# Optimization experiments

Hardware: AMD Instinct MI355X
Metric: run time of the kernel (lower is better)

The kernel has to match this reference:

```python
"""Hybrid autoregressive decoder trunk: 4 macaron layers with interleaved + parallel causal token mixers.

Even layers: short gated convolution (LFM2 style) and Conformer convolution module run as parallel
channel groups behind one combined input projection and one output projection.
Odd layers: LongNet-style dilated sliding-window attention with ALiBi, three dilation branches
(window, dilation) = (128,1), (512,4), (2048,16) merged per head by their softmax denominators.
Every layer: x += 1/2 FFN1(norm x); x += mixer(norm x); x += 1/2 FFN2(norm x); final RMSNorm.

Input  x: (BATCH, SEQ, D_MODEL) float32.
Output  : (BATCH, SEQ, D_MODEL).
"""
import math
import jax, jax.numpy as jnp
from jax import lax
import numpy as np

D_MODEL = 1024
BATCH = 2
SEQ = 8192
DEPTH = 4

N_EVEN = (DEPTH + 1) // 2
N_ODD = DEPTH // 2
D_FF = 2816
RMS_EPS = 1e-6
LN_EPS = 1e-5
SC_WIDTH = D_MODEL // 2
SC_KERNEL = 3
CM_WIDTH = D_MODEL // 2
CM_KERNEL = 31
IN_AB = 3 * SC_WIDTH + 2 * CM_WIDTH
N_HEADS = 16
HEAD_DIM = D_MODEL // N_HEADS
ATTN_WIDTH = N_HEADS * HEAD_DIM
DILATED_BRANCHES = ((128, 1), (512, 4), (2048, 16))
ATTN_BLOCK = 128
NEG_INF = -1e30


def rms_norm(x, g):
    xf = x.astype(jnp.float32)
    y = xf * lax.rsqrt(jnp.mean(xf * xf, axis=-1, keepdims=True) + RMS_EPS)
    return (y * g.astype(jnp.float32)).astype(x.dtype)


def layer_norm(x, g, b):
    xf = x.astype(jnp.float32)
    mu = jnp.mean(xf, axis=-1, keepdims=True)
    xc = xf - mu
    y = xc * lax.rsqrt(jnp.mean(xc * xc, axis=-1, keepdims=True) + LN_EPS)
    return (y * g.astype(jnp.float32) + b.astype(jnp.float32)).astype(x.dtype)


def swiglu_ffn(x, w_gate_up, w_down):
    gate, up = jnp.split(x @ w_gate_up, 2, axis=-1)
    return (jax.nn.silu(gate) * up) @ w_down


def causal_depthwise_conv(x, w):
    k_len, ch = w.shape
    return lax.conv_general_dilated(
        x, w[:, None, :].astype(x.dtype), window_strides=(1,), padding=[(k_len - 1, 0)],
        dimension_numbers=('NWC', 'WIO', 'NWC'), feature_group_count=ch)


def conv_mixers(h, w_in, a_kernel, b_kernel, b_bias, b_ln_g, b_ln_b, w_out):
    z = h @ w_in
    a_b, a_c, a_x, b_val, b_gate = jnp.split(
        z, [SC_WIDTH, 2 * SC_WIDTH, 3 * SC_WIDTH, 3 * SC_WIDTH + CM_WIDTH], axis=-1)
    y_a = a_b * causal_depthwise_conv(a_c * a_x, a_kernel)
    u = b_val * jax.nn.sigmoid(b_gate)
    u = causal_depthwise_conv(u, b_kernel) + b_bias.astype(u.dtype)
    y_b = jax.nn.silu(layer_norm(u, b_ln_g, b_ln_b))
    return jnp.concatenate([y_a, y_b], axis=-1) @ w_out


def alibi_slopes(n_heads):
    return np.array([2.0 ** (-8.0 * (i + 1) / n_heads) for i in range(n_heads)], dtype=np.float32)


def dilated_branch(q, k, v, slopes, window, dil):
    """Causal attention of each query t over keys t, t-dil, ..., t-window (strided gather).
    q, k, v: (B, S, H, Dh). Returns normalised output (B, S, H, Dh) f32 and log-denominator (B, S, H)."""
    bsz, seq, n_h, d_h = q.shape
    span = window // dil
    assert span <= ATTN_BLOCK
    n_sub = seq // dil
    n_pad = -(-n_sub // ATTN_BLOCK) * ATTN_BLOCK
    n_blk = n_pad // ATTN_BLOCK

    def to_blocks(t):
        t = t.reshape(bsz, n_sub, dil, n_h, d_h).transpose(0, 2, 1, 3, 4)
        t = jnp.pad(t, ((0, 0), (0, 0), (0, n_pad - n_sub), (0, 0), (0, 0)))
        return t.reshape(bsz, dil, n_blk, ATTN_BLOCK, n_h, d_h)

    def with_prev(t):
        prev = jnp.pad(t, ((0, 0), (0, 0), (1, 0), (0, 0), (0, 0), (0, 0)))[:, :, :-1]
        return jnp.concatenate([prev, t], axis=3)

    qb = to_blocks(q.astype(jnp.float32)) * (1.0 / math.sqrt(d_h))
    kk = with_prev(to_blocks(k.astype(jnp.float32)))
    vv = with_prev(to_blocks(v.astype(jnp.float32)))

    scores = jnp.einsum('brnqhd,brnkhd->brnhqk', qb, kk)
    q_pos = jnp.arange(ATTN_BLOCK) + ATTN_BLOCK
    k_pos = jnp.arange(2 * ATTN_BLOCK)
    rel = q_pos[:, None] - k_pos[None, :]
    key_abs = jnp.arange(n_blk)[:, None] * ATTN_BLOCK - ATTN_BLOCK + k_pos[None, :]
    valid = ((rel >= 0) & (rel <= span))[None] & (key_abs >= 0)[:, None, :]
    bias = -slopes[:, None, None] * (dil * rel).astype(jnp.float32)[None]
    scores = jnp.where(valid[None, None, :, None], scores + bias, NEG_INF)
    lse = jax.nn.logsumexp(scores, axis=-1)
    p = jnp.exp(scores - lse[..., None])
    out = jnp.einsum('brnhqk,brnkhd->brnqhd', p, vv)

    out = out.reshape(bsz, dil, n_pad, n_h, d_h)[:, :, :n_sub]
    out = out.transpose(0, 2, 1, 3, 4).reshape(bsz, seq, n_h, d_h)
    lse = lse.transpose(0, 1, 2, 4, 3).reshape(bsz, dil, n_pad, n_h)[:, :, :n_sub]
    lse = lse.transpose(0, 2, 1, 3).reshape(bsz, seq, n_h)
    return out, lse


def dilated_attention(h, w_qkv, w_o):
    bsz, seq, _ = h.shape
    qkv = (h @ w_qkv).reshape(bsz, seq, 3, N_HEADS, HEAD_DIM)
    q, k, v = qkv[:, :, 0], qkv[:, :, 1], qkv[:, :, 2]
    slopes = jnp.asarray(alibi_slopes(N_HEADS))
    branches = [dilated_branch(q, k, v, slopes, w, d) for (w, d) in DILATED_BRANCHES]
    outs = jnp.stack([o for o, _ in branches], axis=0)
    lses = jnp.stack([l for _, l in branches], axis=0)
    alpha = jax.nn.softmax(lses, axis=0)
    o = jnp.einsum('gbsh,gbshd->bshd', alpha, outs)
    return o.reshape(bsz, seq, ATTN_WIDTH).astype(h.dtype) @ w_o


def setup_inputs(seed: int = 0) -> dict:
    key = jax.random.key(seed)
    ks = jax.random.split(key, 24)
    f32 = jnp.float32

    def dense(k, shape, fan_in):
        return jax.random.normal(k, shape, f32) * (fan_in ** -0.5)

    def gain(k, shape):
        return 1.0 + 0.01 * jax.random.normal(k, shape, f32)

    def small(k, shape):
        return 0.02 * jax.random.normal(k, shape, f32)

    return {
        'x': jax.random.normal(ks[0], (BATCH, SEQ, D_MODEL), f32),
        'ffn1_norm': gain(ks[1], (DEPTH, D_MODEL)),
        'ffn1_w_gate_up': dense(ks[2], (DEPTH, D_MODEL, 2 * D_FF), D_MODEL),
        'ffn1_w_down': dense(ks[3], (DEPTH, D_FF, D_MODEL), D_FF),
        'mix_norm': gain(ks[4], (DEPTH, D_MODEL)),
        'ffn2_norm': gain(ks[5], (DEPTH, D_MODEL)),
        'ffn2_w_gate_up': dense(ks[6], (DEPTH, D_MODEL, 2 * D_FF), D_MODEL),
        'ffn2_w_down': dense(ks[7], (DEPTH, D_FF, D_MODEL), D_FF),
        'conv_w_in': dense(ks[8], (N_EVEN, D_MODEL, IN_AB), D_MODEL),
        'conv_a_kernel': dense(ks[9], (N_EVEN, SC_KERNEL, SC_WIDTH), SC_KERNEL),
        'conv_b_kernel': dense(ks[10], (N_EVEN, CM_KERNEL, CM_WIDTH), CM_KERNEL),
        'conv_b_bias': small(ks[11], (N_EVEN, CM_WIDTH)),
        'conv_b_ln_gain': gain(ks[12], (N_EVEN, CM_WIDTH)),
        'conv_b_ln_bias': small(ks[13], (N_EVEN, CM_WIDTH)),
        'conv_w_out': dense(ks[14], (N_EVEN, SC_WIDTH + CM_WIDTH, D_MODEL), SC_WIDTH + CM_WIDTH),
        'attn_w_qkv': dense(ks[15], (N_ODD, D_MODEL, 3 * ATTN_WIDTH), D_MODEL),
        'attn_w_o': dense(ks[16], (N_ODD, ATTN_WIDTH, D_MODEL), ATTN_WIDTH),
        'final_norm': gain(ks[17], (D_MODEL,)),
    }


def reference(x, ffn1_norm, ffn1_w_gate_up, ffn1_w_down, mix_norm, ffn2_norm, ffn2_w_gate_up,
              ffn2_w_down, conv_w_in, conv_a_kernel, conv_b_kernel, conv_b_bias, conv_b_ln_gain,
              conv_b_ln_bias, conv_w_out, attn_w_qkv, attn_w_o, final_norm):
    for layer in range(DEPTH):
        x = x + 0.5 * swiglu_ffn(rms_norm(x, ffn1_norm[layer]), ffn1_w_gate_up[layer], ffn1_w_down[layer])
        h = rms_norm(x, mix_norm[layer])
        i = layer // 2
        if layer % 2 == 0:
            x = x + conv_mixers(h, conv_w_in[i], conv_a_kernel[i], conv_b_kernel[i], conv_b_bias[i],
                                conv_b_ln_gain[i], conv_b_ln_bias[i], conv_w_out[i])
        else:
            x = x + dilated_attention(h, attn_w_qkv[i], attn_w_o[i])
        x = x + 0.5 * swiglu_ffn(rms_norm(x, ffn2_norm[layer]), ffn2_w_gate_up[layer], ffn2_w_down[layer])
    return rms_norm(x, final_norm)
```

## Files before the change

### kernel.hip

```cpp
#include <hip/hip_runtime.h>
#include <hip/hip_cooperative_groups.h>
#include <cstdio>
#include <cstdint>
namespace cg = cooperative_groups;
namespace pg8 {
#define PG8_LAS __attribute__((address_space(3)))
typedef unsigned short bf16_t;
typedef short bf16x8 __attribute__((ext_vector_type(8)));
typedef float f32x4 __attribute__((ext_vector_type(4)));
typedef unsigned u32x4 __attribute__((ext_vector_type(4)));
constexpr int BM = 256, BK = 64, HALF = 128, HTB = HALF * BK * 2  , STAGE_BYTES = 8 * HTB, NXCD = 8, WGM = 8;

__host__ __device__ __forceinline__ int lds_byte(int r, int c) { const int st = (r >> 4) * 2 + (c >> 5), rr = r & 15, cc = c & 31, ob = rr * 64 + cc * 2; return st * 1024 + (ob ^ (((ob >> 9) & 1) << 5)); }
__host__ __device__ __forceinline__ void stage_rc(int b, int& R, int& C) { const int st = b / 1024, sb = b % 1024, swz = sb ^ (((sb >> 9) & 1) << 5); R = (st >> 1) * 16 + swz / 64; C = (st & 1) * 32 + (swz % 64) / 2; }
__host__ __device__ __forceinline__ int perm32(int rho) { const int n = rho >> 4, i = rho & 15; return 8 * (i >> 2) + 4 * n + (i & 3); }

struct Unit { int pm, pn; };
struct Gemm { const bf16_t* A; const bf16_t* Bt; int M, N, K; };

struct StaticOrder {
    int nM, nN, nwg, G, c;
    __host__ __device__ void init(int M, int N, int G_, int c_) { nM = M / BM; nN = N / BM; nwg = nM * nN; G = G_; c = c_; }
    __host__ __device__ bool next(int i, Unit& u) const {
        const long L = (long)i * G + c; if (L >= nwg) return false;
// ... 130 lines not shown
        PG8_STAGE(PG8_SB(1, 0), cB + kstep, voffB); PG8_STAGE(PG8_SA(1, 0), cA + kstep, voffA); PG8_STAGE(PG8_SB(1, 1), cB + hstep + kstep, voffB);
        PG8_WAIT_V(6); PG8_BAR;
    }
    for (;;) {
        const bool has_next = S.next(ui + 1, nxt);
        const char* nA = has_next ? (const char*)g.A + (size_t)nxt.pm * tstep : cA; const char* nB = has_next ? (const char*)g.Bt + (size_t)nxt.pn * tstep : cB;
        for (int t = 0; t < nt; t += 2) {
            const bool last = (t == nt - 2);
            const char* a1 = cA + (size_t)(t + 1) * kstep;
            const char* a2 = last ? nA : cA + (size_t)(t + 2) * kstep; const char* b2 = last ? nB : cB + (size_t)(t + 2) * kstep;
            const char* a3 = a2 + kstep; const char* b3 = b2 + kstep;
            if (last && has_next) S.a_ready(nxt);
            if constexpr (SP2) {
            PG8_LDB(B0, 0, 0); PG8_LDB(B1, 0, 1); PG8_SCHED; PG8_LDA(At, 0, 0); PG8_STAGE(PG8_SA(1, 1), a1 + hstep, voffA);
            PG8_WAIT_V(8); PG8_WAIT_L(0); PG8_BAR; PG8_MMA(0, 0, At, B0); PG8_MMA(0, 1, At, B1); PG8_BAR; PG8_SCHED;
            PG8_LDA(At, 0, 1); PG8_STAGE(PG8_SB(0, 0), b2, voffB); PG8_STAGE(PG8_SB(0, 1), b2 + hstep, voffB); PG8_STAGE(PG8_SA(0, 0), a2, voffA);
            PG8_WAIT_V(8); PG8_WAIT_L(0); PG8_BAR; PG8_MMA(1, 0, At, B0); PG8_MMA(1, 1, At, B1); PG8_BAR; PG8_SCHED;
            PG8_LDB(B0, 1, 0); PG8_LDB(B1, 1, 1); PG8_SCHED; PG8_LDA(At, 1, 0); PG8_STAGE(PG8_SA(0, 1), a2 + hstep, voffA);
            PG8_WAIT_V(8); PG8_WAIT_L(0); PG8_BAR; PG8_MMA(0, 0, At, B0); PG8_MMA(0, 1, At, B1); PG8_BAR; PG8_SCHED;
            PG8_LDA(At, 1, 1); PG8_STAGE(PG8_SB(1, 0), b3, voffB); PG8_STAGE(PG8_SB(1, 1), b3 + hstep, voffB); PG8_STAGE(PG8_SA(1, 0), a3, voffA);
            PG8_WAIT_V(8); PG8_WAIT_L(0); PG8_BAR; PG8_MMA(1, 0, At, B0); PG8_MMA(1, 1, At, B1); PG8_BAR; PG8_SCHED;
            } else {
            PG8_LDB(B0, 0, 0); PG8_SCHED; PG8_LDA(At, 0, 0); PG8_STAGE(PG8_SA(1, 1), a1 + hstep, voffA);
            PG8_WAIT_L(8); PG8_BAR; PG8_WAIT_L(0); PG8_MMA(0, 0, At, B0); PG8_BAR; PG8_SCHED;
            PG8_LDB(B1, 0, 1); PG8_STAGE(PG8_SB(0, 0), b2, voffB);
            PG8_BAR; PG8_WAIT_L(0); PG8_MMA(0, 1, At, B1); PG8_BAR;
            PG8_LDA(At, 0, 1); PG8_STAGE(PG8_SA(0, 0), a2, voffA);
            PG8_BAR; PG8_WAIT_L(0); PG8_MMA(1, 0, At, B0); PG8_BAR; PG8_SCHED;
            PG8_STAGE(PG8_SB(0, 1), b2 + hstep, voffB);
            PG8_WAIT_V(6); PG8_BAR; PG8_MMA(1, 1, At, B1); PG8_BAR;
            PG8_LDB(B0, 1, 0); PG8_SCHED; PG8_LDA(At, 1, 0); PG8_STAGE(PG8_SA(0, 1), a2 + hstep, voffA);
            PG8_WAIT_L(8); PG8_BAR; PG8_WAIT_L(0); PG8_MMA(0, 0, At, B0); PG8_BAR; PG8_SCHED;
            PG8_LDB(B1, 1, 1); PG8_STAGE(PG8_SB(1, 0), b3, voffB);
            PG8_BAR; PG8_WAIT_L(0); PG8_MMA(0, 1, At, B1); PG8_BAR;
            PG8_LDA(At, 1, 1); PG8_STAGE(PG8_SA(1, 0), a3, voffA);
            PG8_BAR; PG8_WAIT_L(0); PG8_MMA(1, 0, At, B0); PG8_BAR; PG8_SCHED;
            PG8_STAGE(PG8_SB(1, 1), b3 + hstep, voffB);
            PG8_WAIT_V(6); PG8_BAR; PG8_MMA(1, 1, At, B1); PG8_BAR;
            }
        }
        if constexpr (ALIGN_EPI) { if (wr == 0) PG8_BAR; }
        if constexpr (!Epi::AFTER_DRAIN) { E(acc, cur, wr, wc, fr, fq); S.done(cur); }
        if (!has_next) break;
#pragma unroll
        for (int a = 0; a < 2; ++a)
#pragma unroll
            for (int b = 0; b < 2; ++b)
#pragma unroll
                for (int m = 0; m < 4; ++m)
#pragma unroll
                    for (int n = 0; n < 2; ++n) acc[a][b][m][n] = (f32x4){0.f, 0.f, 0.f, 0.f};
        cur = nxt; cA = nA; cB = nB; ++ui;
        if constexpr (ALIGN_EPI) { if (wr == 1) PG8_BAR; }
    }
    PG8_WAIT_V(0);
    if constexpr (!ALIGN_EPI) { if (wr == 0) PG8_BAR; }
    PG8_BAR;
    if constexpr (Epi::AFTER_DRAIN) { E.fused(acc, cur, wr, wc, fr, fq, lds, wid, lane); S.done(cur); }
#undef PG8_SA
#undef PG8_SB
#undef PG8_STAGE
#undef PG8_LDA
#undef PG8_LDB
#undef PG8_MMA
#undef PG8_WAIT_V
#undef PG8_WAIT_L
#undef PG8_BAR
#undef PG8_SCHED
}
}

#ifndef MK_N_LAUNCHES
#define MK_N_LAUNCHES 1
#endif
constexpr int NWAVES = 8;
constexpr int BATCH = 2, SEQ = 8192, D = 1024, FF = 2816, M = BATCH * SEQ, DEPTH = 4;
constexpr int NIN_CONV = 2560, NQKV = 3072, NHEAD = 16;
constexpr size_t MiB = 1u << 20;
constexpr size_t WS_CTL = 0, CTL_ZERO_BYTES = 2 * MiB;
constexpr size_t WS_SS = 64 * 1024;
constexpr size_t WS_LSE = 2 * MiB;
constexpr size_t WS_W = 8 * MiB, W_STRIDE = 44 * MiB;
constexpr size_t WS_XB = 96 * MiB;
constexpr size_t WS_ACT = 128 * MiB;
constexpr size_t WS_OG = 224 * MiB;
constexpr size_t WS_MG = 320 * MiB;
constexpr size_t WS_END = 352 * MiB;
constexpr size_t OW_GU1 = 0, OW_D1 = OW_GU1 + (size_t)2 * FF * D, OW_MI = OW_D1 + (size_t)D * FF, OW_MO = OW_MI + (size_t)NQKV * D, OW_GU2 = OW_MO + (size_t)D * D, OW_D2 = OW_GU2 + (size_t)2 * FF * D, OW_END = OW_D2 + (size_t)D * FF;
static_assert(OW_END * 2 <= W_STRIDE, "weight buffer");
constexpr int LDS_BYTES = 147456;
constexpr int CW_BAR = 4096;
constexpr int MISC_OFF = 131072 + 320;

#define LAS __attribute__((address_space(3)))
typedef unsigned short bf16;
typedef unsigned v4u __attribute__((ext_vector_type(4)));
typedef unsigned v2u __attribute__((ext_vector_type(2)));
typedef float f32x4 __attribute__((ext_vector_type(4)));
typedef short bf16x8 __attribute__((ext_vector_type(8)));
typedef short s16x4 __attribute__((ext_vector_type(4)));
#define LDS_WAIT() asm volatile("s_waitcnt lgkmcnt(0)" ::: "memory")
__device__ __forceinline__ unsigned pk2(float lo, float hi) { return pg8::cvt_pk_bf16(lo, hi); }
__device__ __forceinline__ int opq(int x) { asm volatile("" : "+v"(x)); return x; }
__device__ __forceinline__ float bf_lo(unsigned u) { return __uint_as_float(u << 16); }
__device__ __forceinline__ float bf_hi(unsigned u) { return __uint_as_float(u & 0xffff0000u); }
__device__ __forceinline__ float wave_sum(float v) {
#pragma unroll
    for (int o = 1; o < 64; o <<= 1) v += __shfl_xor(v, o);
    return v;
}

__device__ __forceinline__ void cvt_item(const float* __restrict__ W, int K, int N, bf16* WT, int dst_row0, int k0, int n0, const float* __restrict__ g, float cs, LAS float* scr, int lane) {
    float wv[32];
#pragma unroll
    for (int i = 0; i < 32; ++i) { const int kk = 2 * i + (lane >> 5); wv[i] = W[(size_t)(k0 + kk) * N + n0 + (lane & 31)]; }
#pragma unroll
    for (int i = 0; i < 32; ++i) { const int kk = 2 * i + (lane >> 5); const float gk = g ? g[k0 + kk] * cs : cs; scr[kk * 33 + (lane & 31)] = wv[i] * gk; }
    LDS_WAIT(); asm volatile("" ::: "memory");
    const int c = lane & 7;
#pragma unroll
    for (int j = 0; j < 4; ++j) { const int n = (lane >> 3) + 8 * j; const LAS float* s = scr + (8 * c) * 33 + n;
        v4u o; o.x = pk2(s[0 * 33], s[1 * 33]); o.y = pk2(s[2 * 33], s[3 * 33]); o.z = pk2(s[4 * 33], s[5 * 33]); o.w = pk2(s[6 * 33], s[7 * 33]);
        *(v4u*)(WT + (size_t)(dst_row0 + n) * K + k0 + 8 * c) = o; }
    LDS_WAIT(); asm volatile("" ::: "memory");
}
struct LayerW { const float *gu1, *d1, *mi, *mo, *gu2, *d2, *g1, *gm, *g2; int even; };
__device__ __forceinline__ void convert_layer(const LayerW& w, bf16* WB, int part, LAS unsigned char* lds, int gw, int NGW, int wave, int lane) {
    LAS float* scr = (LAS float*)(lds + wave * 16384);
    const int nmi = w.even ? NIN_CONV : NQKV;
    const int I_GU = (D / 64) * (2 * FF / 32), I_D = (FF / 64) * (D / 32), I_MI = (D / 64) * (nmi / 32), I_MO = (D / 64) * (D / 32);
    const int NITEMS = part == 0 ? I_GU + I_D : I_GU + I_D + I_MI + I_MO;
    for (int it = gw; it < NITEMS; it += NGW) {
        int r = it;
        if (r < I_GU) { const int nblk = 2 * FF / 32, kb = r / nblk, nb = r % nblk, n0 = nb * 32;
            const int j0 = n0 < FF ? n0 : n0 - FF; const int dst = (j0 >> 7) * 256 + (n0 < FF ? 0 : 128) + (j0 & 127);
            cvt_item(part ? w.gu2 : w.gu1, D, 2 * FF, WB + (part ? OW_GU2 : OW_GU1), dst, kb * 64, n0, part ? w.g2 : w.g1, 1.0f, scr, lane); continue; }
        r -= I_GU;
        if (r < I_D) { const int nblk = D / 32, kb = r / nblk, nb = r % nblk;
            cvt_item(part ? w.d2 : w.d1, FF, D, WB + (part ? OW_D2 : OW_D1), nb * 32, kb * 64, nb * 32, nullptr, 1.0f, scr, lane); continue; }
        r -= I_D;
        if (r < I_MI) { const int nblk = nmi / 32, kb = r / nblk, nb = r % nblk, n0 = nb * 32;
            const float cs = (!w.even && n0 < D) ? 0.125f * 1.4426950408889634f : 1.0f;
            cvt_item(w.mi, D, nmi, WB + OW_MI, n0, kb * 64, n0, w.gm, cs, scr, lane); continue; }
        r -= I_MI;
        { const int nblk = D / 32, kb = r / nblk, nb = r % nblk; cvt_item(w.mo, D, D, WB + OW_MO, nb * 32, kb * 64, nb * 32, nullptr, 1.0f, scr, lane); }
    }
}

constexpr int KP = 144;
constexpr int ATT_K = 0, ATT_V = 272 * KP;
__device__ __forceinline__ void attn_phase(LAS unsigned char* lds, const bf16* __restrict__ QKV, bf16* OG, float* LSE, int G, int vcu) {
    const int tid = opq(threadIdx.x), lane = tid & 63, wid = __builtin_amdgcn_readfirstlane(tid >> 6), fr = lane & 15, fq = lane >> 4;
    const unsigned z1 = (unsigned)opq(0); const v4u zero4 = (v4u){z1, z1, z1, z1};
    for (int i = tid; i < 2 * 144; i += 512) { const int which = i / 144, c = i % 144; *(LAS v4u*)(lds + (which ? ATT_V : ATT_K) + 256 * KP + c * 16) = zero4; }
    f32x4 relf[9];
#pragma unroll
    for (int j = 0; j < 9; ++j)
#pragma unroll
        for (int r = 0; r < 4; ++r) { const int rel = 128 + fr - 16 * j - 4 * fq - r; relf[j][r] = (rel >= 0 && rel <= 128) ? (float)rel : 1e30f; }
    const int total = 3 * BATCH * NHEAD * 64;
    const int per = (total + G - 1) / G, u_beg = vcu * per, u_end = (u_beg + per < total) ? u_beg + per : total;
    v4u kreg[4], vreg[4];
#define ATT_DECODE(u) const int g_ = (u) >> 11, rem_ = (u) & 2047, b_ = rem_ >> 10, h_ = (rem_ >> 6) & 15, rb_ = rem_ & 63, sh_ = 2 * g_, nl_ = 6 - sh_, r_ = rb_ >> nl_, n_ = rb_ & ((1 << nl_) - 1)
#define ATT_PREFETCH(u) do { ATT_DECODE(u); _Pragma("unroll") for (int i = 0; i < 4; ++i) { const int idx = tid + 512 * i, k = idx >> 3, ch = idx & 7; const int j = 128 * (n_ - 1) + k; \
        if (j >= 0) { const bf16* src = QKV + ((size_t)(b_ * SEQ + (j << sh_) + r_)) * NQKV + D + h_ * 64 + ch * 8; kreg[i] = *(const v4u*)src; vreg[i] = *(const v4u*)(src + D); } \
        else { kreg[i] = zero4; vreg[i] = zero4; } } } while (0)
    if (u_beg < u_end) ATT_PREFETCH(u_beg);
    for (int u = u_beg; u < u_end; ++u) {
        __syncthreads();
#pragma unroll
        for (int i = 0; i < 4; ++i) { const int idx = tid + 512 * i, k = idx >> 3, ch = idx & 7; *(LAS v4u*)(lds + ATT_K + k * KP + ch * 16) = kreg[i]; *(LAS v4u*)(lds + ATT_V + k * KP + ch * 16) = vreg[i]; }
        __syncthreads();
        ATT_DECODE(u);
        const int dil = 1 << sh_;
        const size_t qrow = (size_t)(b_ * SEQ + ((128 * n_ + 16 * wid + fr) << sh_) + r_);
        const bf16* qp = QKV + qrow * NQKV + h_ * 64 + fq * 8;
        const bf16x8 qf0 = *(const bf16x8*)qp, qf1 = *(const bf16x8*)(qp + 32);
        if (u + 1 < u_end) ATT_PREFETCH(u + 1);
        const float ncb = -__builtin_amdgcn_exp2f(-0.5f * (float)(h_ + 1)) * (float)dil * 1.4426950408889634f;
        f32x4 s[9];
        const LAS unsigned char* kb = lds + ATT_K + (16 * wid + fr) * KP + fq * 16;
        float mx = -3.0e38f;
#pragma unroll
        for (int j = 0; j < 9; ++j) { const bf16x8 k0 = *(const LAS bf16x8*)(kb + j * 16 * KP), k1 = *(const LAS bf16x8*)(kb + j * 16 * KP + 64);
            f32x4 a = relf[j] * ncb;
            a = __builtin_amdgcn_mfma_f32_16x16x32_bf16(k0, qf0, a, 0, 0, 0); a = __builtin_amdgcn_mfma_f32_16x16x32_bf16(k1, qf1, a, 0, 0, 0);
            if (n_ == 0 && wid + j < 8) a = (f32x4){-1e30f, -1e30f, -1e30f, -1e30f};
            s[j] = a; mx = fmaxf(fmaxf(mx, fmaxf(a[0], a[1])), fmaxf(a[2], a[3])); }
        mx = fmaxf(mx, __shfl_xor(mx, 16)); mx = fmaxf(mx, __shfl_xor(mx, 32));
        float l = 0.f;
#pragma unroll
        for (int j = 0; j < 9; ++j)
#pragma unroll
            for (int r = 0; r < 4; ++r) { const float p = __builtin_amdgcn_exp2f(s[j][r] - mx); s[j][r] = p; l += p; }
        l += __shfl_xor(l, 16); l += __shfl_xor(l, 32);
        f32x4 o[4];
#pragma unroll
        for (int dt = 0; dt < 4; ++dt) o[dt] = (f32x4){0.f, 0.f, 0.f, 0.f};
        const LAS unsigned char* vb = lds + ATT_V + (16 * wid + 4 * fq + (fr >> 2)) * KP + (fr & 3) * 8;
#pragma unroll
        for (int gk = 0; gk < 5; ++gk) {
            v4u pw; pw.x = pk2(s[2 * gk][0], s[2 * gk][1]); pw.y = pk2(s[2 * gk][2], s[2 * gk][3]);
            if (gk < 4) { pw.z = pk2(s[(2 * gk + 1) % 9][0], s[(2 * gk + 1) % 9][1]); pw.w = pk2(s[(2 * gk + 1) % 9][2], s[(2 * gk + 1) % 9][3]); } else { pw.z = 0u; pw.w = 0u; }
            const bf16x8 pb = __builtin_bit_cast(bf16x8, pw);
#pragma unroll
            for (int dt = 0; dt < 4; ++dt) {
                const s16x4 lo = __builtin_bit_cast(s16x4, __builtin_amdgcn_ds_read_tr16_b64_v4i16((LAS s16x4*)(vb + gk * 32 * KP + dt * 32)));
                const s16x4 hi = __builtin_bit_cast(s16x4, __builtin_amdgcn_ds_read_tr16_b64_v4i16((LAS s16x4*)(vb + gk * 32 * KP + 16 * KP + dt * 32)));
                const bf16x8 vf = (bf16x8){lo[0], lo[1], lo[2], lo[3], hi[0], hi[1], hi[2], hi[3]};
                o[dt] = __builtin_amdgcn_mfma_f32_16x16x32_bf16(vf, pb, o[dt], 0, 0, 0);
            }
        }
        const float il = __builtin_amdgcn_rcpf(l);
        bf16* op = OG + (size_t)g_ * M * D + qrow * D + h_ * 64 + 4 * fq;
#pragma unroll
        for (int dt = 0; dt < 4; ++dt) { v2u w; w.x = pk2(o[dt][0] * il, o[dt][1] * il); w.y = pk2(o[dt][2] * il, o[dt][3] * il); *(v2u*)(op + dt * 16) = w; }
        if (fq == 0) LSE[(size_t)g_ * M * NHEAD + qrow * NHEAD + h_] = mx + __builtin_amdgcn_logf(l);
    }
#undef ATT_DECODE
#undef ATT_PREFETCH
}
__device__ __forceinline__ void merge_phase(const bf16* __restrict__ OG, const float* __restrict__ LSE, bf16* MG, int G, int bid) {
    const size_t nth = (size_t)G * 512;
    const int tid = opq(threadIdx.x);
    for (size_t idx = (size_t)bid * 512 + tid; idx < (size_t)M * 128; idx += nth) {
        const size_t row = idx >> 7; const int c = (int)(idx & 127), h = c >> 3;
        const float l0 = LSE[row * NHEAD + h], l1 = LSE[(size_t)M * NHEAD + row * NHEAD + h], l2 = LSE[(size_t)2 * M * NHEAD + row * NHEAD + h];
        const float mx = fmaxf(l0, fmaxf(l1, l2));
        float w0 = __builtin_amdgcn_exp2f(l0 - mx), w1 = __builtin_amdgcn_exp2f(l1 - mx), w2 = __builtin_amdgcn_exp2f(l2 - mx);
        const float inv = __builtin_amdgcn_rcpf(w0 + w1 + w2); w0 *= inv; w1 *= inv; w2 *= inv;
        const v4u a = *(const v4u*)(OG + row * D + c * 8), b = *(const v4u*)(OG + (size_t)M * D + row * D + c * 8), cc = *(const v4u*)(OG + (size_t)2 * M * D + row * D + c * 8);
        v4u o;
#pragma unroll
        for (int i = 0; i < 4; ++i) o[i] = pk2(w0 * bf_lo(a[i]) + w1 * bf_lo(b[i]) + w2 * bf_lo(cc[i]), w0 * bf_hi(a[i]) + w1 * bf_hi(b[i]) + w2 * bf_hi(cc[i]));
        *(v4u*)(MG + row * D + c * 8) = o;
    }
}

__device__ __forceinline__ float sigmoidf_(float x) { return __builtin_amdgcn_rcpf(1.0f + __builtin_amdgcn_exp2f(x * -1.4426950408889634f)); }
__device__ __forceinline__ void conv_phase(LAS unsigned char* lds, const bf16* __restrict__ Z, bf16* CAT, const float* __restrict__ wa, const float* __restrict__ wb, const float* __restrict__ bias,
                                           const float* __restrict__ lng, const float* __restrict__ lnb, int G, int vcu) {
    const int tid = opq(threadIdx.x), lane = tid & 63, wid = __builtin_amdgcn_readfirstlane(tid >> 6), cp = tid & 255, th = tid >> 8;
    LAS float* red = (LAS float*)(lds + 62 * 1024);
    const unsigned z1 = (unsigned)opq(0); const v4u zero4 = (v4u){z1, z1, z1, z1};
    float w0[31], w1[31];
#pragma unroll
    for (int k = 0; k < 31; ++k) { const v2u w = *(const v2u*)(wb + k * 512 + 2 * cp); w0[k] = __uint_as_float(w.x); w1[k] = __uint_as_float(w.y); }
    for (int unit = vcu; unit < M / 32; unit += G) {
        const int row0 = unit * 32, s0 = row0 & (SEQ - 1);
        __syncthreads();
#pragma unroll 1
        for (int hb = 0; hb < 2; ++hb) { v4u bv[4], bg[4];
#pragma unroll
          for (int i = 0; i < 4; ++i) { const int it = tid + 512 * (4 * hb + i), lr = it >> 6, ch = it & 63; bv[i] = zero4; bg[i] = zero4;
              if (it < 62 * 64 && s0 - 30 + lr >= 0) { const bf16* zp = Z + (size_t)(row0 - 30 + lr) * NIN_CONV + 1536 + ch * 8; bv[i] = *(const v4u*)zp; bg[i] = *(const v4u*)(zp + 512); } }
#pragma unroll
          for (int i = 0; i < 4; ++i) { const int it = tid + 512 * (4 * hb + i), lr = it >> 6, ch = it & 63; v4u o;
#pragma unroll
              for (int e = 0; e < 4; ++e) o[e] = pk2(bf_lo(bv[i][e]) * sigmoidf_(bf_lo(bg[i][e])), bf_hi(bv[i][e]) * sigmoidf_(bf_hi(bg[i][e])));
              if (it < 62 * 64) *(LAS v4u*)(lds + lr * 1024 + ch * 16) = o; } }
        __syncthreads();
        float acc[16][2];
        { const v2u b = *(const v2u*)(bias + 2 * cp); const float b0 = __uint_as_float(b.x), b1 = __uint_as_float(b.y);
#pragma unroll
          for (int t = 0; t < 16; ++t) { acc[t][0] = b0; acc[t][1] = b1; } }
        const LAS unsigned char* up = lds + (th * 16) * 1024 + cp * 4;
#pragma unroll
        for (int j = 0; j < 46; ++j) { const unsigned uu = *(const LAS unsigned*)(up + j * 1024); const float ul = bf_lo(uu), uh = bf_hi(uu);
#pragma unroll
            for (int t = 0; t < 16; ++t) { const int k = j - t; if (k >= 0 && k < 31) { acc[t][0] += w0[k] * ul; acc[t][1] += w1[k] * uh; } } }
#pragma unroll
        for (int t = 0; t < 16; ++t) { const float s1 = wave_sum(acc[t][0] + acc[t][1]), s2 = wave_sum(acc[t][0] * acc[t][0] + acc[t][1] * acc[t][1]);
            if (lane == 0) { red[(wid * 16 + t) * 2] = s1; red[(wid * 16 + t) * 2 + 1] = s2; } }
        __syncthreads();
        { const float g0 = lng[2 * cp], g1 = lng[2 * cp + 1], c0 = lnb[2 * cp], c1 = lnb[2 * cp + 1];
#pragma unroll
          for (int t = 0; t < 16; ++t) { float s1 = 0.f, s2 = 0.f;
#pragma unroll
              for (int w = 0; w < 4; ++w) { s1 += red[((th * 4 + w) * 16 + t) * 2]; s2 += red[((th * 4 + w) * 16 + t) * 2 + 1]; }
              const float mean = s1 * (1.0f / 512.0f), var = fmaxf(s2 * (1.0f / 512.0f) - mean * mean, 0.f), rstd = __builtin_amdgcn_rsqf(var + 1e-5f);
              const float y0 = (acc[t][0] - mean) * rstd * g0 + c0, y1 = (acc[t][1] - mean) * rstd * g1 + c1;
              *(unsigned*)(CAT + (size_t)(row0 + th * 16 + t) * D + 512 + 2 * cp) = pk2(y0 * sigmoidf_(y0), y1 * sigmoidf_(y1)); } }
        { const float a00 = wa[2 * cp], a01 = wa[2 * cp + 1], a10 = wa[512 + 2 * cp], a11 = wa[512 + 2 * cp + 1], a20 = wa[1024 + 2 * cp], a21 = wa[1024 + 2 * cp + 1];
          unsigned zc[18], zx[18], zb[16];
#pragma unroll
          for (int t = -2; t < 16; ++t) { const int s = s0 + th * 16 + t; const bf16* zp = Z + (size_t)(row0 + th * 16 + t) * NIN_CONV + 2 * cp; zc[t + 2] = 0u; zx[t + 2] = 0u;
              if (s >= 0) { zc[t + 2] = *(const unsigned*)(zp + 512); zx[t + 2] = *(const unsigned*)(zp + 1024); }
              if (t >= 0) zb[t] = *(const unsigned*)zp; }
          float p2x = 0.f, p2y = 0.f, p1x = 0.f, p1y = 0.f;
#pragma unroll
          for (int t = -2; t < 16; ++t) { const float px = bf_lo(zc[t + 2]) * bf_lo(zx[t + 2]), py = bf_hi(zc[t + 2]) * bf_hi(zx[t + 2]);
              if (t >= 0) { const float y0 = bf_lo(zb[t]) * (a00 * p2x + a10 * p1x + a20 * px), y1 = bf_hi(zb[t]) * (a01 * p2y + a11 * p1y + a21 * py);
                  *(unsigned*)(CAT + (size_t)(row0 + th * 16 + t) * D + 2 * cp) = pk2(y0, y1); }
              p2x = p1x; p2y = p1y; p1x = px; p1y = py; } }
    }
}

typedef __attribute__((address_space(1))) unsigned gu32;
#define XB_TMO      128
#define XB_XCNT(j)  (256  + 64 * (j))
#define XB_XSUB(j)  (1280 + 64 * (j))
#define XB_XGEN(j)  (2304 + 64 * (j))
#define XB_TOP      3328
#define XB_TOPGEN   3392
#define XCD_BAR_WORDS 3456
#define XB_SPIN_CAP (1u << 18)

__device__ __forceinline__ unsigned xb_ld(unsigned* p)              { return __hip_atomic_load(p, __ATOMIC_RELAXED, __HIP_MEMORY_SCOPE_AGENT); }
__device__ __forceinline__ unsigned xb_add(unsigned* p, unsigned v) { return __hip_atomic_fetch_add(p, v, __ATOMIC_RELAXED, __HIP_MEMORY_SCOPE_AGENT); }
__device__ __forceinline__ unsigned xb_xcc_id() { return (unsigned)__builtin_amdgcn_s_getreg((3 << 11) | 20) & 0xFu; }
#define XB_SPIN(cond, bar) do { unsigned _sp = 0; while (cond) { __builtin_amdgcn_s_sleep(1); \
    if ((++_sp & 255u) == 0u) { if (xb_ld(&(bar)[XB_TMO])) break; if (_sp > XB_SPIN_CAP) { atomicAdd(&(bar)[XB_TMO], 1u); break; } } } } while (0)

struct XcdBarrier {
    unsigned* bar; unsigned x;
    volatile LAS unsigned* st;
};

__device__ __forceinline__ XcdBarrier xcd_barrier_post(unsigned* bar, volatile LAS unsigned* st) {
    XcdBarrier b; b.bar = bar; b.x = xb_xcc_id(); b.st = st;
    if (threadIdx.x == 0) (void)xb_add(&bar[XB_XCNT(b.x)], 1u);
    return b;
}
__device__ __forceinline__ void xcd_barrier_complete(unsigned* bar, unsigned x, unsigned& nloc, unsigned& nx) {
    const unsigned G = gridDim.x * gridDim.y * gridDim.z;
    unsigned sum, cnt, mine, sp = 0u;
    for (;;) {
        sum = 0u; cnt = 0u; mine = 0u;
#pragma unroll
        for (unsigned j = 0; j < 16; ++j) { const unsigned c = xb_ld(&bar[XB_XCNT(j)]); sum += c; cnt += (c > 0u) ? 1u : 0u; mine = (j == x) ? c : mine; }
        if (sum == G) break;
        __builtin_amdgcn_s_sleep(1);
        if ((++sp & 255u) == 0u) { if (xb_ld(&bar[XB_TMO])) break; if (sp > XB_SPIN_CAP) { atomicAdd(&bar[XB_TMO], 1u); break; } }
    }
    nloc = mine > 0u ? mine : 1u; nx = cnt > 0u ? cnt : 1u;
}

__device__ __forceinline__ void xcd_barrier(const XcdBarrier& b) {
    asm volatile("s_waitcnt vmcnt(0)" ::: "memory");
    __syncthreads();
    if (threadIdx.x == 0) {
        unsigned* bar = b.bar;
        __builtin_amdgcn_s_waitcnt(0);
        unsigned nloc = b.st[0], nx = b.st[1];
        if (nloc == 0u) { xcd_barrier_complete(bar, b.x, nloc, nx); b.st[0] = nloc; b.st[1] = nx; }
        const unsigned old = xb_add(&bar[XB_XSUB(b.x)], 1u);
        const unsigned gen = old / nloc;
        if (old + 1u == (gen + 1u) * nloc) {
            __builtin_amdgcn_fence(__ATOMIC_RELEASE, "agent");
            asm volatile("s_waitcnt vmcnt(0)" ::: "memory");
            const unsigned og = xb_add(&bar[XB_TOP], 1u);
            const unsigned tg = og / nx;
            if (og + 1u == (tg + 1u) * nx) xb_add(&bar[XB_TOPGEN], 1u);
            else XB_SPIN(xb_ld(&bar[XB_TOPGEN]) == tg, bar);
            __builtin_amdgcn_fence(__ATOMIC_ACQUIRE, "agent");
            xb_add(&bar[XB_XGEN(b.x)], 1u);
            asm volatile("s_waitcnt vmcnt(0)" ::: "memory");
        } else {
            XB_SPIN(xb_ld(&bar[XB_XGEN(b.x)]) == gen, bar);
            __builtin_amdgcn_fence(__ATOMIC_ACQUIRE, "agent");
            asm volatile("s_waitcnt vmcnt(0)" ::: "memory");
        }
    }
    __syncthreads();
}

struct Args { const float* in[18]; float* out; unsigned char* ws; int ph_lo, ph_hi; };
__global__ void __launch_bounds__(NWAVES * 64, 2) mk_fwd(Args args) {
    extern __shared__ __attribute__((aligned(16))) unsigned char lds_raw[];
    LAS unsigned char* lds = (LAS unsigned char*)lds_raw;
    cg::grid_group grid = cg::this_grid();
    for (int u = threadIdx.x; u < (LDS_BYTES - 131072) / 4; u += NWAVES * 64) ((LAS unsigned*)(lds + 131072))[u] = 0u;
    __syncthreads();
    const XcdBarrier xbar = xcd_barrier_post((unsigned*)(args.ws + WS_CTL) + CW_BAR, (volatile LAS unsigned*)(lds + MISC_OFF) + 8);
    const int G = gridDim.x, bx = blockIdx.x, vcu = (G % 8 == 0) ? (bx % 8) * (G / 8) + bx / 8 : bx;
    const int NGW = G * NWAVES;
#define TID_VARS const int tid = opq(threadIdx.x), lane = tid & 63, wave = __builtin_amdgcn_readfirstlane(tid >> 6), gw = vcu * NWAVES + wave; (void)gw; (void)lane
    unsigned char* ws = args.ws;
    float* X = args.out;
    pg8::ss_t* SS = (pg8::ss_t*)(ws + WS_SS); float* LSE = (float*)(ws + WS_LSE);
    bf16* XB = (bf16*)(ws + WS_XB); bf16* ACT = (bf16*)(ws + WS_ACT); bf16* OG = (bf16*)(ws + WS_OG); bf16* MG = (bf16*)(ws + WS_MG);
    const int lo = args.ph_lo, hi = args.ph_hi;
    int ph = 0;
#define PH_ON (ph >= lo && ph < hi)
#define GRID_BAR() do { asm volatile("s_waitcnt vmcnt(0)" ::: "memory"); grid.sync(); __builtin_amdgcn_fence(__ATOMIC_ACQUIRE, "agent"); asm volatile("s_waitcnt vmcnt(0)" ::: "memory"); } while (0)
#ifdef DUP_BAR
#define PH_END do { if (PH_ON && ph + 1 < hi) { GRID_BAR(); GRID_BAR(); } ++ph; } while (0)
#else
#define PH_END do { if (PH_ON && ph + 1 < hi) { if (ph == 0) GRID_BAR(); else xcd_barrier(xbar); } ++ph; } while (0)
#endif
#define MAKE_LW(lw, L) LayerW lw; { const int L_ = (L), i_ = L_ >> 1; lw.even = !(L_ & 1); \
        lw.gu1 = args.in[2] + (size_t)L_ * D * 2 * FF; lw.d1 = args.in[3] + (size_t)L_ * FF * D; lw.gu2 = args.in[6] + (size_t)L_ * D * 2 * FF; lw.d2 = args.in[7] + (size_t)L_ * FF * D; \
        lw.g1 = args.in[1] + L_ * D; lw.gm = args.in[4] + L_ * D; lw.g2 = args.in[5] + L_ * D; \
        lw.mi = lw.even ? args.in[8] + (size_t)i_ * D * NIN_CONV : args.in[15] + (size_t)i_ * D * NQKV; lw.mo = lw.even ? args.in[14] + (size_t)i_ * D * D : args.in[16] + (size_t)i_ * D * D; }

    if (PH_ON) {
        TID_VARS;
        const float* x = args.in[0];
        for (int m = gw; m < M; m += NGW) { const f32x4* xr = (const f32x4*)(x + (size_t)m * D) + lane; f32x4 v[4]; float s = 0.f;
#pragma unroll
            for (int j = 0; j < 4; ++j) { v[j] = xr[64 * j]; s += (v[j].x * v[j].x + v[j].y * v[j].y) + (v[j].z * v[j].z + v[j].w * v[j].w); }
            s = wave_sum(s);
            v2u* bo = (v2u*)(XB + (size_t)m * D) + lane;
#pragma unroll
            for (int j = 0; j < 4; ++j) { v2u w; w.x = pk2(v[j].x, v[j].y); w.y = pk2(v[j].z, v[j].w); bo[64 * j] = w; }
            if (lane == 0) SS[m] = (pg8::ss_t)(s * pg8::SS_SCALE); }
        MAKE_LW(lw, 0); convert_layer(lw, (bf16*)(ws + WS_W), 0, lds, gw, NGW, wave, lane);
    }
    PH_END;

    for (int sb = 0; sb < 3 * DEPTH; ++sb) {
        const int L = sb / 3, kind = sb % 3, even = !(L & 1);
        bf16* WB = (bf16*)(ws + WS_W + (size_t)(L & 1) * W_STRIDE);
        pg8::ss_t* ss_in = SS + (size_t)sb * M; pg8::ss_t* ss_out = SS + (size_t)(sb + 1) * M;
        if (kind != 1) {
            if (PH_ON) { pg8::Gemm g{XB, WB + (kind ? OW_GU2 : OW_GU1), M, 2 * FF, D}; pg8::StaticOrder S; S.init(M, 2 * FF, G, bx);
                pg8::EpiSwiglu E{ACT, FF, ss_in};

#ifndef NO_G1
                pg8::gemm_phase<pg8::EpiSwiglu, pg8::StaticOrder, true, true>(lds, g, S, E);
#endif
#ifdef DUP_G1
                xcd_barrier(xbar); pg8::gemm_phase<pg8::EpiSwiglu, pg8::StaticOrder, true, true>(lds, g, S, E);
#endif
                { const int nwg = (M / 256) * (2 * FF / 256), ntail = nwg % G, cl = (kind == 0) ? L : L + 1;
                  if (ntail > 0 && bx >= ntail && cl < DEPTH) { TID_VARS; MAKE_LW(lw, cl);
                      convert_layer(lw, (bf16*)(ws + WS_W + (size_t)(cl & 1) * W_STRIDE), kind == 0 ? 1 : 0, lds, (bx - ntail) * NWAVES + wave, (G - ntail) * NWAVES, wave, lane); }
                  else if (ntail == 0 && cl < DEPTH) { TID_VARS; MAKE_LW(lw, cl); convert_layer(lw, (bf16*)(ws + WS_W + (size_t)(cl & 1) * W_STRIDE), kind == 0 ? 1 : 0, lds, gw, NGW, wave, lane); } }
            }
            PH_END;
            if (PH_ON) { pg8::Gemm g{ACT, WB + (kind ? OW_D2 : OW_D1), M, D, FF}; pg8::StaticOrder S; S.init(M, D, G, bx);
                pg8::EpiResid E{XB, ss_out, 0.5f};
#ifndef NO_G2
                pg8::gemm_phase<pg8::EpiResid, pg8::StaticOrder, true, true>(lds, g, S, E);
#endif
#ifdef DUP_G2
                xcd_barrier(xbar); { pg8::EpiResid E2{XB, SS + (size_t)13 * M, 0.0f}; pg8::gemm_phase<pg8::EpiResid, pg8::StaticOrder, true, true>(lds, g, S, E2); }
#endif
            }
            PH_END;
        } else {
            const int nmi = even ? NIN_CONV : NQKV;
            if (PH_ON) { pg8::Gemm g{XB, WB + OW_MI, M, nmi, D}; pg8::StaticOrder S; S.init(M, nmi, G, bx);
                pg8::EpiScale E{ACT, nmi, ss_in};

#ifndef NO_G3
                pg8::gemm_phase<pg8::EpiScale, pg8::StaticOrder, true, true>(lds, g, S, E);
#endif
#ifdef DUP_G3
                xcd_barrier(xbar); pg8::gemm_phase<pg8::EpiScale, pg8::StaticOrder, true, true>(lds, g, S, E);
#endif
            }
            PH_END;
            if (PH_ON) {
                const int i = L >> 1;
                if (even) {
#ifndef NO_CONV
                    conv_phase(lds, ACT, OG, args.in[9] + i * 3 * 512, args.in[10] + i * 31 * 512, args.in[11] + i * 512, args.in[12] + i * 512, args.in[13] + i * 512, G, vcu);
#endif
#ifdef DUP_CONV
                    __syncthreads(); conv_phase(lds, ACT, OG, args.in[9] + i * 3 * 512, args.in[10] + i * 31 * 512, args.in[11] + i * 512, args.in[12] + i * 512, args.in[13] + i * 512, G, vcu);
#endif
                } else {
#ifndef NO_ATT
                    attn_phase(lds, ACT, OG, LSE, G, vcu);
#endif
#ifdef DUP_ATT
                    __syncthreads(); attn_phase(lds, ACT, OG, LSE, G, vcu);
#endif
                }
            }
            PH_END;
            if (!even) { if (PH_ON) { merge_phase(OG, LSE, MG, G, vcu);
#ifdef DUP_MERGE
                xcd_barrier(xbar); merge_phase(OG, LSE, MG, G, vcu);
#endif
            } PH_END; }
            if (PH_ON) { pg8::Gemm g{even ? OG : MG, WB + OW_MO, M, D, D}; pg8::StaticOrder S; S.init(M, D, G, bx);
                pg8::EpiResid E{XB, ss_out, 1.0f};
#ifndef NO_G4
                pg8::gemm_phase<pg8::EpiResid, pg8::StaticOrder, true, true>(lds, g, S, E);
#endif
#ifdef DUP_G4
                xcd_barrier(xbar); { pg8::EpiResid E2{XB, SS + (size_t)13 * M, 0.0f}; pg8::gemm_phase<pg8::EpiResid, pg8::StaticOrder, true, true>(lds, g, S, E2); }
#endif
            }
            PH_END;
        }
    }
    if (PH_ON) {
        TID_VARS;
        const float* gf = args.in[17]; const pg8::ss_t* ssf = SS + (size_t)12 * M;
        f32x4 gv[4];
#pragma unroll
        for (int j = 0; j < 4; ++j) gv[j] = ((const f32x4*)gf)[64 * j + lane];
        for (int m = gw; m < M; m += NGW) { f32x4* xo = (f32x4*)(X + (size_t)m * D) + lane; const v2u* xb = (const v2u*)(XB + (size_t)m * D) + lane; const float rs = pg8::rstd_of(ssf, m);
#pragma unroll
            for (int j = 0; j < 4; ++j) { const v2u w = xb[64 * j]; const f32x4 v = (f32x4){bf_lo(w.x), bf_hi(w.x), bf_lo(w.y), bf_hi(w.y)}; xo[64 * j] = v * rs * gv[j]; } }
    }
    ++ph;
}
constexpr int N_PHASES = 1 + 2 * (2 + 3 + 2) + 2 * (2 + 4 + 2) + 1;

extern "C" void kernel_launch(void* const* d_in, const int* in_sizes, int n_in, void* d_out, int out_size, void* d_ws, size_t ws_size, hipStream_t stream) {
    static int grid = 0;
    if (grid == 0) {
        if (n_in != 18 || in_sizes[0] != M * D || out_size != M * D || ws_size < WS_END) { fprintf(stderr, "kernel_launch: unexpected shapes (n_in %d, in0 %d, out %d, ws %zu)\n", n_in, n_in > 0 ? in_sizes[0] : -1, out_size, ws_size); grid = -1; return; }
        int dev = 0, cus = 0, per_cu = 0;
        hipGetDevice(&dev); hipDeviceGetAttribute(&cus, hipDeviceAttributeMultiprocessorCount, dev);
        if (hipFuncSetAttribute((const void*)mk_fwd, hipFuncAttributeMaxDynamicSharedMemorySize, LDS_BYTES) != hipSuccess) { fprintf(stderr, "kernel_launch: hipFuncSetAttribute failed\n"); grid = -1; return; }
        if (hipOccupancyMaxActiveBlocksPerMultiprocessor(&per_cu, (const void*)mk_fwd, NWAVES * 64, LDS_BYTES) != hipSuccess || per_cu < 1) { fprintf(stderr, "kernel_launch: occupancy query says %d\n", per_cu); per_cu = 1; }
        (void)hipGetLastError();
        grid = cus * (per_cu > 1 ? 1 : per_cu);
    }
    if (grid < 0) return;
    hipMemsetAsync((char*)d_ws + WS_CTL, 0, CTL_ZERO_BYTES, stream);
    Args a{};
    for (int i = 0; i < 18; ++i) a.in[i] = (const float*)d_in[i];
    a.out = (float*)d_out; a.ws = (unsigned char*)d_ws;
#if MK_N_LAUNCHES == 1
    a.ph_lo = 0; a.ph_hi = N_PHASES;
    void* kargs[] = {&a};
    hipError_t e = hipLaunchCooperativeKernel((const void*)mk_fwd, dim3(grid), dim3(NWAVES * 64), kargs, LDS_BYTES, stream);
    if (e != hipSuccess) fprintf(stderr, "kernel_launch: cooperative launch failed: %s (grid %d)\n", hipGetErrorString(e), grid);
#else
    for (int p = 0; p < N_PHASES; ++p) { a.ph_lo = p; a.ph_hi = p + 1; hipLaunchKernelGGL(mk_fwd, dim3(grid), dim3(NWAVES * 64), LDS_BYTES, stream, a); }
#endif
}
```

Baseline: 3.102 ms.

## Reuse previous K/V block across attention units via LDS ping-pong slots

The attention phase previously reloaded both the previous and current 128-key blocks from global memory for every query block. It now keeps two LDS slots in ping-pong fashion, so each unit only prefetches the new current block and reuses the prior block already resident, roughly halving K/V global loads and register staging. Separately, the first-phase grid.sync is replaced by the XCD barrier, with a single up-front grid sync when the kernel is launched once. Reuse assumes consecutive units belong to the same sequence and head with n incrementing, and an extra prologue load is needed at each work-range start.

```diff
diff --git a/kernel.hip b/kernel.hip
--- a/kernel.hip
+++ b/kernel.hip
@@ -306,7 +306,7 @@
 __device__ __forceinline__ void attn_phase(LAS unsigned char* lds, const bf16* __restrict__ QKV, bf16* OG, float* LSE, int G, int vcu) {
     const int tid = opq(threadIdx.x), lane = tid & 63, wid = __builtin_amdgcn_readfirstlane(tid >> 6), fr = lane & 15, fq = lane >> 4;
     const unsigned z1 = (unsigned)opq(0); const v4u zero4 = (v4u){z1, z1, z1, z1};
-    for (int i = tid; i < 2 * 144; i += 512) { const int which = i / 144, c = i % 144; *(LAS v4u*)(lds + (which ? ATT_V : ATT_K) + 256 * KP + c * 16) = zero4; }
+    for (int i = tid; i < 2 * 272 * KP / 16; i += 512) *(LAS v4u*)(lds + i * 16) = zero4;
     f32x4 relf[9];
 #pragma unroll
     for (int j = 0; j < 9; ++j)
@@ -314,29 +314,33 @@
         for (int r = 0; r < 4; ++r) { const int rel = 128 + fr - 16 * j - 4 * fq - r; relf[j][r] = (rel >= 0 && rel <= 128) ? (float)rel : 1e30f; }
     const int total = 3 * BATCH * NHEAD * 64;
     const int per = (total + G - 1) / G, u_beg = vcu * per, u_end = (u_beg + per < total) ? u_beg + per : total;
-    v4u kreg[4], vreg[4];
+    v4u kreg[2], vreg[2];
 #define ATT_DECODE(u) const int g_ = (u) >> 11, rem_ = (u) & 2047, b_ = rem_ >> 10, h_ = (rem_ >> 6) & 15, rb_ = rem_ & 63, sh_ = 2 * g_, nl_ = 6 - sh_, r_ = rb_ >> nl_, n_ = rb_ & ((1 << nl_) - 1)
-#define ATT_PREFETCH(u) do { ATT_DECODE(u); _Pragma("unroll") for (int i = 0; i < 4; ++i) { const int idx = tid + 512 * i, k = idx >> 3, ch = idx & 7; const int j = 128 * (n_ - 1) + k; \
-        if (j >= 0) { const bf16* src = QKV + ((size_t)(b_ * SEQ + (j << sh_) + r_)) * NQKV + D + h_ * 64 + ch * 8; kreg[i] = *(const v4u*)src; vreg[i] = *(const v4u*)(src + D); } \
-        else { kreg[i] = zero4; vreg[i] = zero4; } } } while (0)
-    if (u_beg < u_end) ATT_PREFETCH(u_beg);
+#define ATT_PREFETCH(u, nb) do { ATT_DECODE(u); _Pragma("unroll") for (int i = 0; i < 2; ++i) { const int idx = tid + 512 * i, k = idx >> 3, ch = idx & 7; const int j = 128 * (n_ + (nb)) + k; \
+        const bf16* src = QKV + ((size_t)(b_ * SEQ + (j << sh_) + r_)) * NQKV + D + h_ * 64 + ch * 8; kreg[i] = *(const v4u*)src; vreg[i] = *(const v4u*)(src + D); } } while (0)
+#define ATT_STORE(slot) do { _Pragma("unroll") for (int i = 0; i < 2; ++i) { const int idx = tid + 512 * i, k = idx >> 3, ch = idx & 7; \
+        *(LAS v4u*)(lds + ATT_K + ((slot) * 128 + k) * KP + ch * 16) = kreg[i]; *(LAS v4u*)(lds + ATT_V + ((slot) * 128 + k) * KP + ch * 16) = vreg[i]; } } while (0)
+    int p = 0;
+    __syncthreads();
+    if (u_beg < u_end) { { ATT_DECODE(u_beg); if (n_ > 0) { ATT_PREFETCH(u_beg, -1); ATT_STORE(0); } }
+        ATT_PREFETCH(u_beg, 0); }
     for (int u = u_beg; u < u_end; ++u) {
         __syncthreads();
-#pragma unroll
-        for (int i = 0; i < 4; ++i) { const int idx = tid + 512 * i, k = idx >> 3, ch = idx & 7; *(LAS v4u*)(lds + ATT_K + k * KP + ch * 16) = kreg[i]; *(LAS v4u*)(lds + ATT_V + k * KP + ch * 16) = vreg[i]; }
+        ATT_STORE(1 - p);
         __syncthreads();
         ATT_DECODE(u);
         const int dil = 1 << sh_;
         const size_t qrow = (size_t)(b_ * SEQ + ((128 * n_ + 16 * wid + fr) << sh_) + r_);
         const bf16* qp = QKV + qrow * NQKV + h_ * 64 + fq * 8;
         const bf16x8 qf0 = *(const bf16x8*)qp, qf1 = *(const bf16x8*)(qp + 32);
-        if (u + 1 < u_end) ATT_PREFETCH(u + 1);
+        if (u + 1 < u_end) ATT_PREFETCH(u + 1, 0);
         const float ncb = -__builtin_amdgcn_exp2f(-0.5f * (float)(h_ + 1)) * (float)dil * 1.4426950408889634f;
         f32x4 s[9];
-        const LAS unsigned char* kb = lds + ATT_K + (16 * wid + fr) * KP + fq * 16;
+#define ATT_ROWB(T) ((T) < 8 ? p * 128 + 16 * (T) : ((T) < 16 ? (1 - p) * 128 + 16 * ((T) - 8) : 256))
+        const LAS unsigned char* kb = lds + ATT_K + fr * KP + fq * 16;
         float mx = -3.0e38f;
 #pragma unroll
-        for (int j = 0; j < 9; ++j) { const bf16x8 k0 = *(const LAS bf16x8*)(kb + j * 16 * KP), k1 = *(const LAS bf16x8*)(kb + j * 16 * KP + 64);
+        for (int j = 0; j < 9; ++j) { const int rbk = ATT_ROWB(wid + j); const bf16x8 k0 = *(const LAS bf16x8*)(kb + rbk * KP), k1 = *(const LAS bf16x8*)(kb + rbk * KP + 64);
             f32x4 a = relf[j] * ncb;
             a = __builtin_amdgcn_mfma_f32_16x16x32_bf16(k0, qf0, a, 0, 0, 0); a = __builtin_amdgcn_mfma_f32_16x16x32_bf16(k1, qf1, a, 0, 0, 0);
             if (n_ == 0 && wid + j < 8) a = (f32x4){-1e30f, -1e30f, -1e30f, -1e30f};
@@ -351,16 +355,17 @@
         f32x4 o[4];
 #pragma unroll
         for (int dt = 0; dt < 4; ++dt) o[dt] = (f32x4){0.f, 0.f, 0.f, 0.f};
-        const LAS unsigned char* vb = lds + ATT_V + (16 * wid + 4 * fq + (fr >> 2)) * KP + (fr & 3) * 8;
+        const LAS unsigned char* vb = lds + ATT_V + (4 * fq + (fr >> 2)) * KP + (fr & 3) * 8;
 #pragma unroll
         for (int gk = 0; gk < 5; ++gk) {
             v4u pw; pw.x = pk2(s[2 * gk][0], s[2 * gk][1]); pw.y = pk2(s[2 * gk][2], s[2 * gk][3]);
             if (gk < 4) { pw.z = pk2(s[(2 * gk + 1) % 9][0], s[(2 * gk + 1) % 9][1]); pw.w = pk2(s[(2 * gk + 1) % 9][2], s[(2 * gk + 1) % 9][3]); } else { pw.z = 0u; pw.w = 0u; }
             const bf16x8 pb = __builtin_bit_cast(bf16x8, pw);
+            const int rv0 = ATT_ROWB(wid + 2 * gk), rv1 = ATT_ROWB(wid + 2 * gk + 1);
 #pragma unroll
             for (int dt = 0; dt < 4; ++dt) {
-                const s16x4 lo = __builtin_bit_cast(s16x4, __builtin_amdgcn_ds_read_tr16_b64_v4i16((LAS s16x4*)(vb + gk * 32 * KP + dt * 32)));
-                const s16x4 hi = __builtin_bit_cast(s16x4, __builtin_amdgcn_ds_read_tr16_b64_v4i16((LAS s16x4*)(vb + gk * 32 * KP + 16 * KP + dt * 32)));
+                const s16x4 lo = __builtin_bit_cast(s16x4, __builtin_amdgcn_ds_read_tr16_b64_v4i16((LAS s16x4*)(vb + rv0 * KP + dt * 32)));
+                const s16x4 hi = __builtin_bit_cast(s16x4, __builtin_amdgcn_ds_read_tr16_b64_v4i16((LAS s16x4*)(vb + rv1 * KP + dt * 32)));
                 const bf16x8 vf = (bf16x8){lo[0], lo[1], lo[2], lo[3], hi[0], hi[1], hi[2], hi[3]};
                 o[dt] = __builtin_amdgcn_mfma_f32_16x16x32_bf16(vf, pb, o[dt], 0, 0, 0);
             }
@@ -370,7 +375,10 @@
 #pragma unroll
         for (int dt = 0; dt < 4; ++dt) { v2u w; w.x = pk2(o[dt][0] * il, o[dt][1] * il); w.y = pk2(o[dt][2] * il, o[dt][3] * il); *(v2u*)(op + dt * 16) = w; }
         if (fq == 0) LSE[(size_t)g_ * M * NHEAD + qrow * NHEAD + h_] = mx + __builtin_amdgcn_logf(l);
-    }
+        p ^= 1;
+    }
+#undef ATT_STORE
+#undef ATT_ROWB
 #undef ATT_DECODE
 #undef ATT_PREFETCH
 }
@@ -526,6 +534,9 @@
     cg::grid_group grid = cg::this_grid();
     for (int u = threadIdx.x; u < (LDS_BYTES - 131072) / 4; u += NWAVES * 64) ((LAS unsigned*)(lds + 131072))[u] = 0u;
     __syncthreads();
+#if MK_N_LAUNCHES == 1
+    grid.sync();
+#endif
     const XcdBarrier xbar = xcd_barrier_post((unsigned*)(args.ws + WS_CTL) + CW_BAR, (volatile LAS unsigned*)(lds + MISC_OFF) + 8);
     const int G = gridDim.x, bx = blockIdx.x, vcu = (G % 8 == 0) ? (bx % 8) * (G / 8) + bx / 8 : bx;
     const int NGW = G * NWAVES;
@@ -539,9 +550,9 @@
 #define PH_ON (ph >= lo && ph < hi)
 #define GRID_BAR() do { asm volatile("s_waitcnt vmcnt(0)" ::: "memory"); grid.sync(); __builtin_amdgcn_fence(__ATOMIC_ACQUIRE, "agent"); asm volatile("s_waitcnt vmcnt(0)" ::: "memory"); } while (0)
 #ifdef DUP_BAR
-#define PH_END do { if (PH_ON && ph + 1 < hi) { GRID_BAR(); GRID_BAR(); } ++ph; } while (0)
+#define PH_END do { if (PH_ON && ph + 1 < hi) { if (ph == 0) GRID_BAR(); else { xcd_barrier(xbar); xcd_barrier(xbar); } } ++ph; } while (0)
 #else
-#define PH_END do { if (PH_ON && ph + 1 < hi) { if (ph == 0) GRID_BAR(); else xcd_barrier(xbar); } ++ph; } while (0)
+#define PH_END do { if (PH_ON && ph + 1 < hi) xcd_barrier(xbar); ++ph; } while (0)
 #endif
 #define MAKE_LW(lw, L) LayerW lw; { const int L_ = (L), i_ = L_ >> 1; lw.even = !(L_ & 1); \
         lw.gu1 = args.in[2] + (size_t)L_ * D * 2 * FF; lw.d1 = args.in[3] + (size_t)L_ * FF * D; lw.gu2 = args.in[6] + (size_t)L_ * D * 2 * FF; lw.d2 = args.in[7] + (size_t)L_ * FF * D; \
```

Result: no change. 3.072 ms (-1.0%).
